# Performance work log

Measured on AMD Instinct MI355X. Metric: run time of the kernel, lower is better.

The kernel has to match this reference:

```python
import math
import jax, jax.numpy as jnp
from jax import lax
import numpy as np

D_MODEL = 1024
BATCH = 1
SEQ = 16384
DEPTH = 4
DEC_BATCH = 8
DEC_SEQ = 2048

GRID_W = 64
HEAD_DIM = 64
A_HEADS = 4
A_KV_HEADS = 2
B_HEADS = 4
B_KV_HEADS = 2
WINDOW = 128
BAND_BLOCK = 128
C_HEADS = 4
C_NOPE = 64
C_ROPE = 32
C_V = 64
C_Q_LORA = 384
C_KV_LORA = 256
D_HEADS = 4
D_HEAD_DIM = 32
N_BRANCH = 4
BRANCH_W = 256
D_FF = 2816
Q_BLOCK = 128
ROPE_THETA = 10000.0
EPS = 1e-6
NEG_BIG = -1e30
PROJ_SIZES = (A_HEADS * HEAD_DIM, A_KV_HEADS * HEAD_DIM, A_KV_HEADS * HEAD_DIM,
              B_HEADS * HEAD_DIM, B_KV_HEADS * HEAD_DIM, B_KV_HEADS * HEAD_DIM,
              C_Q_LORA, C_KV_LORA, C_ROPE,
              2 * D_HEADS * D_HEAD_DIM, 2 * D_HEADS * D_HEAD_DIM, 2 * D_HEADS * D_HEAD_DIM,
              N_BRANCH * D_MODEL)
PROJ_COLS = sum(PROJ_SIZES)


def rms_norm(x, g):
    xf = x.astype(jnp.float32)
    y = xf * lax.rsqrt(jnp.mean(xf * xf, axis=-1, keepdims=True) + EPS)
    return (y * g.astype(jnp.float32)).astype(x.dtype)


def rope_cos_sin(pos, dim):
    inv = 1.0 / (ROPE_THETA ** (jnp.arange(0, dim, 2, dtype=jnp.float32) / dim))
    ang = pos[:, None] * inv[None, :]
    ang = jnp.concatenate([ang, ang], axis=-1)
    return jnp.cos(ang), jnp.sin(ang)


def rotate_half(x):
    x1, x2 = jnp.split(x, 2, axis=-1)
    return jnp.concatenate([-x2, x1], axis=-1)


def apply_rope(x, cos, sin):
    c = cos[:, None, :].astype(x.dtype)
    s = sin[:, None, :].astype(x.dtype)
    return x * c + rotate_half(x) * s


def axial_rope(x, row_cs, col_cs):
    half = x.shape[-1] // 2
    return jnp.concatenate([apply_rope(x[..., :half], *row_cs),
                            apply_rope(x[..., half:], *col_cs)], axis=-1)


def sweep_query_blocks(fn, q):
    b, s = q.shape[0], q.shape[1]
    nb = s // Q_BLOCK
    qb = jnp.moveaxis(q.reshape((b, nb, Q_BLOCK) + q.shape[2:]), 1, 0)
    out = jnp.moveaxis(lax.map(fn, qb), 0, 1)
    return out.reshape((b, s) + out.shape[3:])


def dense_gqa(q, k, v, scale):
    def block(qb):
        s = jnp.einsum('bqhgd,bkhd->bhgqk', qb, k).astype(jnp.float32) * scale
        p = jax.nn.softmax(s, axis=-1).astype(v.dtype)
        return jnp.einsum('bhgqk,bkhd->bqhgd', p, v)
    return sweep_query_blocks(block, q)


def banded_sink_gqa(q, k, v, sink, scale):
    b, s, hkv, g, d = q.shape
    nb = s // BAND_BLOCK
    qb = q.reshape(b, nb, BAND_BLOCK, hkv, g, d)
    pad = ((0, 0), (BAND_BLOCK, BAND_BLOCK), (0, 0), (0, 0))
    kp = jnp.pad(k, pad).reshape(b, nb + 2, BAND_BLOCK, hkv, d)
    vp = jnp.pad(v, pad).reshape(b, nb + 2, BAND_BLOCK, hkv, v.shape[-1])
    kw = jnp.concatenate([kp[:, :-2], kp[:, 1:-1], kp[:, 2:]], axis=2)
    vw = jnp.concatenate([vp[:, :-2], vp[:, 1:-1], vp[:, 2:]], axis=2)
    sc = jnp.einsum('bnqhgd,bnkhd->bnhgqk', qb, kw).astype(jnp.float32) * scale
    qpos = jnp.arange(BAND_BLOCK)[:, None]
    kpos = jnp.arange(3 * BAND_BLOCK)[None, :] - BAND_BLOCK
    in_window = jnp.abs(kpos - qpos) <= WINDOW
    abs_k = jnp.arange(nb)[:, None] * BAND_BLOCK + kpos
    in_range = (abs_k >= 0) & (abs_k < s)
    valid = in_window[None, :, :] & in_range[:, None, :]
    sc = jnp.where(valid[None, :, None, None, :, :], sc, NEG_BIG)
    sink_col = jnp.broadcast_to(sink.reshape(hkv, g)[None, None, :, :, None, None].astype(jnp.float32),
                                sc.shape[:-1] + (1,))
    p = jax.nn.softmax(jnp.concatenate([sc, sink_col], axis=-1), axis=-1)[..., :-1]
    o = jnp.einsum('bnhgqk,bnkhd->bnqhgd', p.astype(v.dtype), vw)
    return o.reshape(b, s, hkv, g, v.shape[-1])


def differential_attention(q, k, v, lam, scale):
    def block(qb):
        sc = jnp.einsum('bqhcd,bkhcd->bhcqk', qb, k).astype(jnp.float32) * scale
        p = jax.nn.softmax(sc, axis=-1)
        a = (p[:, :, 0] - lam * p[:, :, 1]).astype(v.dtype)
        return jnp.einsum('bhqk,bkhd->bqhd', a, v)
    return sweep_query_blocks(block, q)


def swiglu(x, wi, wo):
    gate, up = jnp.split(x @ wi, 2, axis=-1)
    return (jax.nn.silu(gate) * up) @ wo


def token_mixing(xn, w_in, a_qk_g, b_sink, c_q_g, c_kv_g, c_w_uq, c_w_ukv,
                 d_lam, d_sub_g, w_branch, w_out, lambda_init, ropes):
    row_cs, col_cs, rope64, rope32 = ropes
    b, s, _ = xn.shape
    proj = xn @ w_in
    offs = np.cumsum(PROJ_SIZES)[:-1].tolist()
    (aq, ak, av, bq, bk, bv, cq, ckv, ckpe, dq, dk, dv, gl) = jnp.split(proj, offs, axis=-1)

    aq = axial_rope(rms_norm(aq.reshape(b, s, A_HEADS, HEAD_DIM), a_qk_g[0]), row_cs, col_cs)
    ak = axial_rope(rms_norm(ak.reshape(b, s, A_KV_HEADS, HEAD_DIM), a_qk_g[1]), row_cs, col_cs)
    av = av.reshape(b, s, A_KV_HEADS, HEAD_DIM)
    oa = dense_gqa(aq.reshape(b, s, A_KV_HEADS, A_HEADS // A_KV_HEADS, HEAD_DIM), ak, av,
                   HEAD_DIM ** -0.5)

    bq = apply_rope(bq.reshape(b, s, B_HEADS, HEAD_DIM), *rope64)
    bk = apply_rope(bk.reshape(b, s, B_KV_HEADS, HEAD_DIM), *rope64)
    bv = bv.reshape(b, s, B_KV_HEADS, HEAD_DIM)
    ob = banded_sink_gqa(bq.reshape(b, s, B_KV_HEADS, B_HEADS // B_KV_HEADS, HEAD_DIM), bk, bv,
                         b_sink, HEAD_DIM ** -0.5)

    cqh = (rms_norm(cq, c_q_g) @ c_w_uq).reshape(b, s, C_HEADS, C_NOPE + C_ROPE)
    q_nope, q_pe = cqh[..., :C_NOPE], apply_rope(cqh[..., C_NOPE:], *rope32)
    kvh = (rms_norm(ckv, c_kv_g) @ c_w_ukv).reshape(b, s, C_HEADS, C_NOPE + C_V)
    k_nope, cv = kvh[..., :C_NOPE], kvh[..., C_NOPE:]
    k_pe = apply_rope(ckpe.reshape(b, s, 1, C_ROPE), *rope32)
    cq_full = jnp.concatenate([q_nope, q_pe], axis=-1)
    ck_full = jnp.concatenate([k_nope, jnp.broadcast_to(k_pe, (b, s, C_HEADS, C_ROPE))], axis=-1)
    oc = dense_gqa(cq_full[:, :, :, None, :], ck_full, cv, (C_NOPE + C_ROPE) ** -0.5)

    dq = apply_rope(dq.reshape(b, s, 2 * D_HEADS, D_HEAD_DIM), *rope32).reshape(b, s, D_HEADS, 2, D_HEAD_DIM)
    dk = apply_rope(dk.reshape(b, s, 2 * D_HEADS, D_HEAD_DIM), *rope32).reshape(b, s, D_HEADS, 2, D_HEAD_DIM)
    dv = dv.reshape(b, s, D_HEADS, 2 * D_HEAD_DIM)
    lf = d_lam.astype(jnp.float32)
    lam = jnp.exp(jnp.sum(lf[0] * lf[1])) - jnp.exp(jnp.sum(lf[2] * lf[3])) + lambda_init
    od = differential_attention(dq, dk, dv, lam, D_HEAD_DIM ** -0.5)
    od = rms_norm(od, d_sub_g) * (1.0 - lambda_init)

    branches = jnp.stack([oa.reshape(b, s, BRANCH_W), ob.reshape(b, s, BRANCH_W),
                          oc.reshape(b, s, BRANCH_W), od.reshape(b, s, BRANCH_W)], axis=2)
    gates = jax.nn.sigmoid(gl.reshape(b, s, N_BRANCH, D_MODEL))
    merged = jnp.sum(gates * jnp.einsum('bsnc,ncd->bsnd', branches, w_branch), axis=2)
    return merged @ w_out


def run_trunk(x, norm_g, w_in, a_qk_norm, b_sink, c_q_norm, c_kv_norm, c_w_uq, c_w_ukv,
              d_lambda, d_subln, w_branch, w_out, ffn_wi, ffn_wo):
    s = x.shape[1]
    rows = s // GRID_W
    row = jnp.repeat(jnp.arange(rows, dtype=jnp.float32), GRID_W)
    col = jnp.tile(jnp.arange(GRID_W, dtype=jnp.float32), rows)
    pos = jnp.arange(s, dtype=jnp.float32)
    ropes = (rope_cos_sin(row, HEAD_DIM // 2), rope_cos_sin(col, HEAD_DIM // 2),
             rope_cos_sin(pos, HEAD_DIM), rope_cos_sin(pos, C_ROPE))
    for l in range(DEPTH):
        g = norm_g[l]
        lambda_init = 0.8 - 0.6 * math.exp(-0.3 * l)
        x = x + 0.5 * rms_norm(swiglu(rms_norm(x, g[0]), ffn_wi[l, 0], ffn_wo[l, 0]), g[1])
        mix = token_mixing(rms_norm(x, g[2]), w_in[l], a_qk_norm[l], b_sink[l], c_q_norm[l],
                           c_kv_norm[l], c_w_uq[l], c_w_ukv[l], d_lambda[l], d_subln[l],
                           w_branch[l], w_out[l], lambda_init, ropes)
        x = x + rms_norm(mix, g[3])
        x = x + 0.5 * rms_norm(swiglu(rms_norm(x, g[4]), ffn_wi[l, 1], ffn_wo[l, 1]), g[5])
    return x


def setup_inputs(seed: int = 0) -> dict:
    key = jax.random.key(seed)
    ks = jax.random.split(key, 17)
    f32 = jnp.float32
    nrm = lambda k, shp, sc: jax.random.normal(k, shp, f32) * sc
    return {
        "x_prompt": nrm(ks[0], (BATCH, SEQ, D_MODEL), 1.0),
        "x_sample": nrm(ks[1], (DEC_BATCH, DEC_SEQ, D_MODEL), 1.0),
        "norm_g": 1.0 + nrm(ks[2], (DEPTH, 6, D_MODEL), 0.05),
        "w_in": nrm(ks[3], (DEPTH, D_MODEL, PROJ_COLS), D_MODEL ** -0.5),
        "a_qk_norm": 1.0 + nrm(ks[4], (DEPTH, 2, HEAD_DIM), 0.05),
        "b_sink": nrm(ks[5], (DEPTH, B_HEADS), 0.5),
        "c_q_norm": 1.0 + nrm(ks[6], (DEPTH, C_Q_LORA), 0.05),
        "c_kv_norm": 1.0 + nrm(ks[7], (DEPTH, C_KV_LORA), 0.05),
        "c_w_uq": nrm(ks[8], (DEPTH, C_Q_LORA, C_HEADS * (C_NOPE + C_ROPE)), C_Q_LORA ** -0.5),
        "c_w_ukv": nrm(ks[9], (DEPTH, C_KV_LORA, C_HEADS * (C_NOPE + C_V)), C_KV_LORA ** -0.5),
        "d_lambda": nrm(ks[10], (DEPTH, 4, D_HEAD_DIM), 0.1),
        "d_subln": 1.0 + nrm(ks[11], (DEPTH, 2 * D_HEAD_DIM), 0.05),
        "w_branch": nrm(ks[12], (DEPTH, N_BRANCH, BRANCH_W, D_MODEL), BRANCH_W ** -0.5),
        "w_out": nrm(ks[13], (DEPTH, D_MODEL, D_MODEL), D_MODEL ** -0.5),
        "ffn_wi": nrm(ks[14], (DEPTH, 2, D_MODEL, 2 * D_FF), D_MODEL ** -0.5),
        "ffn_wo": nrm(ks[15], (DEPTH, 2, D_FF, D_MODEL), D_FF ** -0.5),
    }


def reference(x_prompt, x_sample, norm_g, w_in, a_qk_norm, b_sink, c_q_norm, c_kv_norm,
              c_w_uq, c_w_ukv, d_lambda, d_subln, w_branch, w_out, ffn_wi, ffn_wo):
    y_prompt = run_trunk(x_prompt, norm_g, w_in, a_qk_norm, b_sink, c_q_norm, c_kv_norm,
                         c_w_uq, c_w_ukv, d_lambda, d_subln, w_branch, w_out, ffn_wi, ffn_wo)
    y_sample = run_trunk(x_sample, norm_g, w_in, a_qk_norm, b_sink, c_q_norm, c_kv_norm,
                         c_w_uq, c_w_ukv, d_lambda, d_subln, w_branch, w_out, ffn_wi, ffn_wo)
    return (y_prompt, y_sample)
```

## Files before the change

kernel.hip:

```cpp
#include <hip/hip_runtime.h>
#include <hip/hip_cooperative_groups.h>
#include <cstdio>
#include <cstdint>
#include <type_traits>
namespace cg = cooperative_groups;

#ifndef MULTI_LAUNCH
#define MULTI_LAUNCH 0
#endif

#define DI __device__ __forceinline__
typedef unsigned short u16;
typedef __attribute__((ext_vector_type(8))) short bf16x8;
typedef __attribute__((ext_vector_type(16))) float f32x16;
typedef __attribute__((ext_vector_type(2))) float f32x2_t;
typedef __attribute__((ext_vector_type(2))) __bf16 bf16x2_t;

constexpr int T = 32768;
constexpr int DM = 1024;
constexpr int DFF = 2816;
constexpr int NPROJ = 6560;
constexpr int SEQ0 = 16384;
constexpr int DSEQ = 2048;
constexpr float EPS = 1e-6f;
constexpr int NTHR = 512;
constexpr int LSTR = 72;
constexpr int SMEM_BYTES = 2 * 2 * 256 * LSTR * 2;

constexpr size_t W_WI = 0;
constexpr size_t W_WO = W_WI + 2ull * 5632 * 1024;
constexpr size_t W_WIN = W_WO + 2ull * 1024 * 2816;
constexpr size_t W_WUQ = W_WIN + 6656ull * 1024;
constexpr size_t W_WUKV = W_WUQ + 512ull * 384;
constexpr size_t W_WB = W_WUKV + 512ull * 256;
constexpr size_t W_WOUT = W_WB + 1024ull * 1024;
constexpr size_t W_TOTAL = W_WOUT + 1024ull * 1024;

constexpr size_t OFF_W = 0;
constexpr size_t OFF_XN = OFF_W + W_TOTAL * 2;
constexpr size_t OFF_R2 = OFF_XN + (size_t)T * 1024 * 2;
constexpr size_t OFF_QKV = OFF_R2 + (size_t)T * 4096 * 2;
constexpr size_t OFF_SS = OFF_QKV + (size_t)T * 3456 * 2;
constexpr size_t OFF_R64 = OFF_SS + (size_t)T * 20 * 4;
constexpr size_t OFF_R32 = OFF_R64 + 16384ull * 32 * 8;
constexpr size_t OFF_DS = OFF_R32 + 16384ull * 16 * 8;
constexpr size_t WS_NEEDED = OFF_DS + (size_t)T * 256 * 4;

constexpr size_t Q_QA = 0;
constexpr size_t Q_KA = (size_t)T * 256;
constexpr size_t Q_VTA = (size_t)T * 384;
constexpr size_t Q_QB = (size_t)T * 512;
constexpr size_t Q_KB = (size_t)T * 768;
constexpr size_t Q_VTB = (size_t)T * 896;
constexpr size_t Q_CQ = (size_t)T * 1024;
constexpr size_t Q_CKV = (size_t)T * 1408;
constexpr size_t Q_QC = (size_t)T * 1664;
constexpr size_t Q_KC = (size_t)T * 2048;
constexpr size_t Q_VTC = (size_t)T * 2432;
constexpr size_t Q_QD = (size_t)T * 2688;
constexpr size_t Q_KD = (size_t)T * 2944;
constexpr size_t Q_VTD = (size_t)T * 3200;
constexpr size_t Q_MERGED = 0;
constexpr size_t Q_Y = (size_t)T * 1024;

struct Params {
  const float* x_prompt; const float* x_sample; const float* norm_g; const float* w_in;
  const float* a_qk_norm; const float* b_sink; const float* c_q_norm; const float* c_kv_norm;
  const float* c_w_uq; const float* c_w_ukv; const float* d_lambda; const float* d_subln;
  const float* w_branch; const float* w_out; const float* ffn_wi; const float* ffn_wo;
  float* out; char* ws;
  int phase_lo; int phase_hi; int coop; int pad0;
};

DI unsigned pk2(float a, float b) {
  f32x2_t v = {a, b};
  bf16x2_t r = __builtin_convertvector(v, bf16x2_t);
  return __builtin_bit_cast(unsigned, r);
}
DI u16 f2bf(float a) { return (u16)(pk2(a, 0.f) & 0xffffu); }
DI float bf2f(unsigned bits16) { return __uint_as_float(bits16 << 16); }
DI int crow(int v, int h) { return (v & 3) + 8 * (v >> 2) + 4 * h; }
DI int pos_of(int tok) { return tok < SEQ0 ? tok : ((tok - SEQ0) & (DSEQ - 1)); }
#define MFMA32(a, b, c) __builtin_amdgcn_mfma_f32_32x32x16_bf16((a), (b), (c), 0, 0, 0)

typedef __attribute__((ext_vector_type(4))) unsigned u32x4;
DI u32x4 gld16(const void* p) { u32x4 r; asm volatile("global_load_dwordx4 %0, %1, off" : "=v"(r) : "v"(p)); return r; }
DI void wait_vm0(u32x4& a) { asm volatile("s_waitcnt vmcnt(0)" : "+v"(a) :: "memory"); }
DI void wait_vm0(u32x4& a, u32x4& b) { asm volatile("s_waitcnt vmcnt(0)" : "+v"(a), "+v"(b) :: "memory"); }
DI void wait_vm0(u32x4& a, u32x4& b, u32x4& c) { asm volatile("s_waitcnt vmcnt(0)" : "+v"(a), "+v"(b), "+v"(c) :: "memory"); }
DI void wait_vm0(u32x4& a, u32x4& b, u32x4& c, u32x4& d) { asm volatile("s_waitcnt vmcnt(0)" : "+v"(a), "+v"(b), "+v"(c), "+v"(d) :: "memory"); }
DI int opaque_tid() { int t = threadIdx.x; asm volatile("" : "+v"(t)); return t; }
DI float wave_sum(float v) {
#pragma unroll
  for (int m = 32; m >= 1; m >>= 1) v += __shfl_xor(v, m);
  return v;
}

DI void rope32_blk(f32x16& a, const float2* __restrict__ tab, int h) {
#pragma unroll
  for (int v = 0; v < 8; ++v) {
    float2 cs = tab[crow(v, h)];
    float x1 = a[v], x2 = a[v + 8];
    a[v] = x1 * cs.x - x2 * cs.y;
    a[v + 8] = x2 * cs.x + x1 * cs.y;
  }
// ... 7 lines not shown
    a1[v] = x2 * cs.x + x1 * cs.y;
  }
}
DI void store_rows(u16* __restrict__ base, int ld, int col0, const f32x16& a, int tok, int h) {
#pragma unroll
  for (int vq = 0; vq < 4; ++vq) {
    uint2 pk;
    pk.x = pk2(a[4 * vq], a[4 * vq + 1]);
    pk.y = pk2(a[4 * vq + 2], a[4 * vq + 3]);
    *(uint2*)(base + (size_t)tok * ld + col0 + 8 * vq + 4 * h) = pk;
  }
}
DI void store_T(u16* __restrict__ base, int row0, const f32x16& a, int tok, int h) {
  const int tp = (tok & ~12) | ((tok & 4) << 1) | ((tok & 8) >> 1);
#pragma unroll
  for (int v = 0; v < 16; ++v) base[(size_t)(row0 + crow(v, h)) * T + tp] = f2bf(a[v]);
}

enum { M_FFNUP = 0, M_Y = 1, M_PROJ = 2, M_CUQ = 3, M_CUKV = 4, M_MERGE = 5, M_GATE = 6 };

template <int MODE, int NJ>
DI void gemm_epilogue(f32x16 (&acc)[2][NJ], int fbase, int tbase, int r, int h, const Params& P, int layer) {
  char* ws = P.ws;
  u16* qkv = (u16*)(ws + OFF_QKV);
  const float2* R64 = (const float2*)(ws + OFF_R64);
  const float2* R32 = (const float2*)(ws + OFF_R32);
  float* SS = (float*)(ws + OFF_SS);
  if constexpr (MODE == M_FFNUP) {
    u16* H = (u16*)(ws + OFF_R2);
    const int hf0 = (fbase >> 6) * 32;
#pragma unroll
    for (int j = 0; j < NJ; ++j) {
      const int tok = tbase + j * 32 + r;
      f32x16 o;
#pragma unroll
      for (int v = 0; v < 16; ++v) {
        float g = acc[0][j][v], u = acc[1][j][v];
        o[v] = g / (1.f + __expf(-g)) * u;
      }
      store_rows(H, DFF, hf0, o, tok, h);
    }
  } else if constexpr (MODE == M_Y) {
    float* Y = (float*)(qkv + Q_Y);
#pragma unroll
    for (int j = 0; j < NJ; ++j) {
      const int tok = tbase + j * 32 + r;
#pragma unroll
      for (int i = 0; i < 2; ++i)
#pragma unroll
        for (int vq = 0; vq < 4; ++vq) {
          float4 o = {acc[i][j][4 * vq], acc[i][j][4 * vq + 1], acc[i][j][4 * vq + 2], acc[i][j][4 * vq + 3]};
          *(float4*)(Y + (size_t)tok * DM + fbase + i * 32 + 8 * vq + 4 * h) = o;
        }
    }
  } else if constexpr (MODE == M_PROJ) {
    if (fbase < 384) {
      const bool isK = fbase >= 256;
      const float* g = P.a_qk_norm + layer * 128 + (isK ? 64 : 0);
      u16* dst = qkv + (isK ? Q_KA : Q_QA);
      const int ld = isK ? 128 : 256;
      const int c0 = isK ? fbase - 256 : fbase;
      float gv[2][16];
#pragma unroll
      for (int i = 0; i < 2; ++i)
#pragma unroll
        for (int v = 0; v < 16; ++v) gv[i][v] = g[i * 32 + crow(v, h)];
#pragma unroll
// ... 90 lines not shown
        const int pos = pos_of(tok);
        rope32_blk(acc[0][j], R32 + (size_t)pos * 16, h);
#pragma unroll
        for (int hd = 0; hd < 4; ++hd) store_rows(qkv + Q_KC, 384, hd * 96 + 64, acc[0][j], tok, h);
      }
    }
  } else if constexpr (MODE == M_GATE) {
    u16* G = (u16*)(ws + OFF_R2);
#pragma unroll
    for (int j = 0; j < NJ; ++j) {
      const int tok = tbase + j * 32 + r;
#pragma unroll
      for (int i = 0; i < 2; ++i) {
        f32x16 o;
#pragma unroll
        for (int v = 0; v < 16; ++v) o[v] = 1.f / (1.f + __expf(-acc[i][j][v]));
        store_rows(G, 4096, fbase + i * 32, o, tok, h);
      }
    }
  } else if constexpr (MODE == M_CUQ) {
    if (fbase >= 384) return;
#pragma unroll
    for (int j = 0; j < NJ; ++j) {
      const int tok = tbase + j * 32 + r;
      const int pos = pos_of(tok);
      float ss = 0.f;
#pragma unroll
      for (int b = 0; b < 12; ++b) ss += SS[(size_t)tok * 20 + b];
      const float rs = rsqrtf(ss * (1.f / 384.f) + EPS);
#pragma unroll
      for (int i = 0; i < 2; ++i) {
        const int blk = (fbase >> 5) + i;
// ... 13 lines not shown
      const float rs = rsqrtf(ss * (1.f / 256.f) + EPS);
#pragma unroll
      for (int i = 0; i < 2; ++i) {
        const int blk = (fbase >> 5) + i;
        const int hd = blk >> 2, q = blk & 3;
#pragma unroll
        for (int v = 0; v < 16; ++v) acc[i][j][v] *= rs;
        if (q < 2) store_rows(qkv + Q_KC, 384, hd * 96 + q * 32, acc[i][j], tok, h);
        else store_T(qkv + Q_VTC, hd * 64 + (q - 2) * 32, acc[i][j], tok, h);
      }
    }
  } else if constexpr (MODE == M_MERGE) {
#pragma unroll
    for (int j = 0; j < NJ; ++j) {
      const int tok = tbase + j * 32 + r;
      store_rows(qkv + Q_MERGED, 1024, fbase, acc[0][j], tok, h);
      store_rows(qkv + Q_MERGED, 1024, fbase + 32, acc[1][j], tok, h);
    }
  }
}

template <int MODE, int NJ>
DI void gemm_tile(const u16* __restrict__ Wt, const u16* __restrict__ X, int ldx, int K, int f0, int t0, char* smem,
                  const Params& P, int layer) {
  constexpr int XROWS = NJ * 64;
  u16* sW = (u16*)smem;
  u16* sX = sW + 2 * 256 * LSTR;
  const int tid = opaque_tid(), lane = tid & 63, wave = tid >> 6, r = lane & 31, h = lane >> 5;
  const int wf = wave & 3, wt = wave >> 2;
  f32x16 acc[2][NJ];
  f32x16 tot[2][MODE == M_MERGE ? NJ : 1];
#pragma unroll
  for (int i = 0; i < 2; ++i)
#pragma unroll
    for (int j = 0; j < NJ; ++j)
#pragma unroll
      for (int v = 0; v < 16; ++v) acc[i][j][v] = 0.f;
  if constexpr (MODE == M_MERGE) {
#pragma unroll
    for (int i = 0; i < 2; ++i)
#pragma unroll
      for (int j = 0; j < NJ; ++j)
#pragma unroll
        for (int v = 0; v < 16; ++v) tot[i][j][v] = 0.f;
  }
  const int nk = K >> 6;
  u32x4 wreg[4], xreg[NJ];
  const int crow_ = tid >> 3, ccol = (tid & 7) * 8;
  const u16* wp = Wt + (size_t)(f0 + crow_) * K + ccol;
  const u16* xp = X + (size_t)(t0 + crow_) * ldx + ccol;

  auto gload = [&](int kt) {
#pragma unroll
    for (int i = 0; i < 4; ++i) wreg[i] = gld16(wp + (size_t)(i * 64) * K + kt * 64);
#pragma unroll
    for (int i = 0; i < NJ; ++i) xreg[i] = gld16(xp + (size_t)(i * 64) * ldx + kt * 64);
  };
  auto sstore = [&](int buf) {
    wait_vm0(wreg[0], wreg[1], wreg[2], wreg[3]);
    if constexpr (NJ == 4) wait_vm0(xreg[0], xreg[1], xreg[2], xreg[3]);
    else wait_vm0(xreg[0], xreg[1]);
#pragma unroll
    for (int i = 0; i < 4; ++i) *(u32x4*)(sW + (buf * 256 + i * 64 + crow_) * LSTR + ccol) = wreg[i];
#pragma unroll
    for (int i = 0; i < NJ; ++i) *(u32x4*)(sX + (buf * XROWS + i * 64 + crow_) * LSTR + ccol) = xreg[i];
  };
  const int fbase = f0 + wf * 64, tbase = t0 + wt * (NJ * 32);

  gload(0);
  sstore(0);
  __syncthreads();
  for (int kt = 0; kt < nk; ++kt) {
    const int buf = kt & 1;
    if (kt + 1 < nk) gload(kt + 1);
    const u16* aW = sW + (buf * 256 + wf * 64 + r) * LSTR + h * 8;
    const u16* aX = sX + (buf * XROWS + wt * (NJ * 32) + r) * LSTR + h * 8;
#pragma unroll
    for (int ks = 0; ks < 4; ++ks) {
      bf16x8 wfrag[2], xfrag[NJ];
#pragma unroll
      for (int i = 0; i < 2; ++i) wfrag[i] = *(const bf16x8*)(aW + i * 32 * LSTR + ks * 16);
#pragma unroll
      for (int j = 0; j < NJ; ++j) xfrag[j] = *(const bf16x8*)(aX + j * 32 * LSTR + ks * 16);
#pragma unroll
      for (int i = 0; i < 2; ++i)
#pragma unroll
        for (int j = 0; j < NJ; ++j) acc[i][j] = MFMA32(wfrag[i], xfrag[j], acc[i][j]);
    }
    if constexpr (MODE == M_MERGE) {
      if ((kt & 3) == 3) {
        const int br = kt >> 2;
        const u16* G = (const u16*)(P.ws + OFF_R2);
#pragma unroll
        for (int j = 0; j < NJ; ++j) {
          const int tok = tbase + j * 32 + r;
#pragma unroll
          for (int i = 0; i < 2; ++i)
#pragma unroll
            for (int vq = 0; vq < 4; ++vq) {
              uint2 gp = *(const uint2*)(G + (size_t)tok * 4096 + br * 1024 + fbase + i * 32 + 8 * vq + 4 * h);
              tot[i][j][4 * vq + 0] += bf2f(gp.x & 0xffffu) * acc[i][j][4 * vq + 0];
              tot[i][j][4 * vq + 1] += bf2f(gp.x >> 16) * acc[i][j][4 * vq + 1];
              tot[i][j][4 * vq + 2] += bf2f(gp.y & 0xffffu) * acc[i][j][4 * vq + 2];
              tot[i][j][4 * vq + 3] += bf2f(gp.y >> 16) * acc[i][j][4 * vq + 3];
              acc[i][j][4 * vq + 0] = 0.f; acc[i][j][4 * vq + 1] = 0.f;
              acc[i][j][4 * vq + 2] = 0.f; acc[i][j][4 * vq + 3] = 0.f;
            }
        }
      }
    }
    if (kt + 1 < nk) sstore(buf ^ 1);
    __syncthreads();
  }
  if constexpr (MODE == M_MERGE) gemm_epilogue<MODE, NJ>(tot, fbase, tbase, r, h, P, layer);
  else gemm_epilogue<MODE, NJ>(acc, fbase, tbase, r, h, P, layer);
}

template <int MODE, int NJ>
DI void gemm_phase(const u16* Wt, const u16* X, int ldx, int K, int nF, char* smem, const Params& P, int layer) {
  constexpr int TT = NJ * 64;
  const int nT = T / TT;
  const int ntiles = nF * nT;
  for (int idx = blockIdx.x; idx < ntiles; idx += gridDim.x) {
    const int tt_lo = idx & 15;
    const int rest = idx >> 4;
    const int ft = rest % nF;
    const int tt = (rest / nF) * 16 + tt_lo;
    gemm_tile<MODE, NJ>(Wt, X, ldx, K, ft * 256, tt * TT, smem, P, layer);
  }
}

template <int DQK, int NCOMP, bool BAND, int EPI>
DI void attn_item(const u16* __restrict__ Q, int ldq, const u16* __restrict__ Kp, int ldk, const u16* __restrict__ Vt,
                  int qtok0, int kbeg, int kend, float sc_l2, float sink_l2, float lam, float onorm,
                  const float* __restrict__ subg, u16* __restrict__ O, float* __restrict__ DS, char* smem) {
  constexpr int DC = DQK / NCOMP;
  constexpr int KS = DC / 16;
  constexpr int KEYS = (NCOMP == 1) ? 128 : 64;
  constexpr int KSTR = DQK + 8, VSTR = KEYS + 8;
  constexpr int KCH = DQK / 8, VCH = KEYS / 8;
  constexpr int NKC = KEYS * KCH / NTHR, NVC = 64 * VCH / NTHR;
  constexpr int KSLOT = KEYS * KSTR, VSLOT = 64 * VSTR;
  u16* sK = (u16*)smem;
// ... 20 lines not shown
  }

  const u16* kg[NKC]; int kso[NKC];
#pragma unroll
  for (int i = 0; i < NKC; ++i) {
    const int c = tid + i * NTHR;
    const int row = c / KCH, cc = c % KCH;
    kg[i] = Kp + (size_t)(kbeg + row) * ldk + cc * 8;
    kso[i] = row * KSTR + cc * 8;
  }
  const u16* vg[NVC]; int vso[NVC];
#pragma unroll
  for (int i = 0; i < NVC; ++i) {
    const int c = tid + i * NTHR;
    const int row = c / VCH, cc = c % VCH;
    vg[i] = Vt + (size_t)row * T + kbeg + cc * 8;
    vso[i] = row * VSTR + cc * 8;
  }
  u32x4 kreg[NKC], vreg[NVC];
  auto loadK = [&](int t) {
#pragma unroll
    for (int i = 0; i < NKC; ++i) kreg[i] = gld16(kg[i] + (size_t)t * KEYS * ldk);
  };
  auto loadV = [&](int t) {
#pragma unroll
    for (int i = 0; i < NVC; ++i) vreg[i] = gld16(vg[i] + t * KEYS);
  };
  auto waitK = [&]() {
    if constexpr (NKC == 1) wait_vm0(kreg[0]);
    else if constexpr (NKC == 2) wait_vm0(kreg[0], kreg[1]);
    else wait_vm0(kreg[0], kreg[1], kreg[2]);
  };
  auto waitV = [&]() {
    if constexpr (NVC == 1) wait_vm0(vreg[0]);
    else wait_vm0(vreg[0], vreg[1]);
  };
  auto storeK = [&](int slot) {
#pragma unroll
    for (int i = 0; i < NKC; ++i) *(u32x4*)(sK + slot * KSLOT + kso[i]) = kreg[i];
  };
  auto storeV = [&](int slot) {
// ... 163 lines not shown
          Oa[0][d][4 * vq] = a0; Oa[0][d][4 * vq + 1] = a1; Oa[0][d][4 * vq + 2] = a2; Oa[0][d][4 * vq + 3] = a3;
          ss += a0 * a0 + a1 * a1 + a2 * a2 + a3 * a3;
        }
      ss += __shfl_xor(ss, 32);
      const float rs = rsqrtf(ss * (1.f / 64.f) + EPS) * onorm;
#pragma unroll
      for (int d = 0; d < 2; ++d)
#pragma unroll
        for (int v = 0; v < 16; ++v) Oa[0][d][v] *= rs * subg[d * 32 + crow(v, h)];
    } else {
#pragma unroll
      for (int d = 0; d < 2; ++d)
#pragma unroll
        for (int v = 0; v < 16; ++v) Oa[0][d][v] *= inv[0];
    }
    store_rows(O, 1024, 0, Oa[0][0], qtok, h);
    store_rows(O, 1024, 32, Oa[0][1], qtok, h);
  }
  __syncthreads();
}

DI void attn_phase(const Params& P, int layer, char* smem) {
  char* ws = P.ws;
  u16* qkv = (u16*)(ws + OFF_QKV);
  u16* BR = (u16*)(ws + OFF_XN);
  const float L2E = 1.4426950408889634f;
  const float lambda_init = 0.8f - 0.6f * __expf(-0.3f * (float)layer);
  float lam;
  {
    const float* dl = P.d_lambda + layer * 128;
    float s1 = 0.f, s2 = 0.f;
    for (int i = 0; i < 32; ++i) { s1 += dl[i] * dl[32 + i]; s2 += dl[64 + i] * dl[96 + i]; }
// ... 49 lines not shown
                 const float* __restrict__ gnext, bool from_inputs) {
  const int tid = opaque_tid();
  const int lane = tid & 63, wave = tid >> 6;
  u16* XN = (u16*)(P.ws + OFF_XN);
  for (int tok = blockIdx.x * 8 + wave; tok < T; tok += gridDim.x * 8) {
    const float* xs = from_inputs ? (tok < SEQ0 ? P.x_prompt + (size_t)tok * DM : P.x_sample + (size_t)(tok - SEQ0) * DM)
                                  : P.out + (size_t)tok * DM;
    float4 x[4];
#pragma unroll
    for (int i = 0; i < 4; ++i) x[i] = *(const float4*)(xs + (i * 64 + lane) * 4);
    if (Y) {
      float4 y[4];
      float ss = 0.f;
#pragma unroll
      for (int i = 0; i < 4; ++i) {
        y[i] = *(const float4*)(Y + (size_t)tok * DM + (i * 64 + lane) * 4);
        ss += y[i].x * y[i].x + y[i].y * y[i].y + y[i].z * y[i].z + y[i].w * y[i].w;
      }
      ss = wave_sum(ss);
      const float rs = rsqrtf(ss * (1.f / 1024.f) + EPS) * coef;
#pragma unroll
      for (int i = 0; i < 4; ++i) {
        float4 g = *(const float4*)(gpost + (i * 64 + lane) * 4);
        x[i].x += y[i].x * rs * g.x; x[i].y += y[i].y * rs * g.y;
        x[i].z += y[i].z * rs * g.z; x[i].w += y[i].w * rs * g.w;
      }
    }
#pragma unroll
    for (int i = 0; i < 4; ++i) *(float4*)(P.out + (size_t)tok * DM + (i * 64 + lane) * 4) = x[i];
    if (gnext) {
      float ss = 0.f;
#pragma unroll
      for (int i = 0; i < 4; ++i) ss += x[i].x * x[i].x + x[i].y * x[i].y + x[i].z * x[i].z + x[i].w * x[i].w;
      ss = wave_sum(ss);
      const float rs = rsqrtf(ss * (1.f / 1024.f) + EPS);
#pragma unroll
      for (int i = 0; i < 4; ++i) {
        float4 g = *(const float4*)(gnext + (i * 64 + lane) * 4);
        uint2 pk;
        pk.x = pk2(x[i].x * rs * g.x, x[i].y * rs * g.y);
        pk.y = pk2(x[i].z * rs * g.z, x[i].w * rs * g.w);
        *(uint2*)(XN + (size_t)tok * DM + (i * 64 + lane) * 4) = pk;
      }
    }
  }
}

DI int colmap(int mode, int n, int nsrc) {
  if (mode == 1) { return ((n >> 5) & 1) * DFF + (n >> 6) * 32 + (n & 31); }
  if (mode == 2) {
    if (n < 1664) return n;
    if (n < 2432) return n + 32;
    if (n < 2464) return n - 2432 + 1664;
    if (n < 2560) return -1;
    return n - 96;
  }
  return n < nsrc ? n : -1;
}
DI void conv_job(u16* __restrict__ dst, const float* __restrict__ src, int Nd, int K, int lds, int mode,
                 const float* __restrict__ kscale) {
  const int total = Nd * (K >> 3);
  const int gthreads = gridDim.x * NTHR;
  for (int idx = blockIdx.x * NTHR + opaque_tid(); idx < total; idx += gthreads) {
    const int n = idx % Nd, k8 = idx / Nd;
    const int col = colmap(mode, n, lds);
    float v[8];
#pragma unroll
    for (int j = 0; j < 8; ++j) {
      float x = 0.f;
      if (col >= 0) {
        x = src[(size_t)(k8 * 8 + j) * lds + col];
        if (kscale) x *= kscale[k8 * 8 + j];
      }
      v[j] = x;
    }
    uint4 pk = {pk2(v[0], v[1]), pk2(v[2], v[3]), pk2(v[4], v[5]), pk2(v[6], v[7])};
    *(uint4*)(dst + (size_t)n * K + k8 * 8) = pk;
  }
}
DI void convert_layer(const Params& P, int l) {
  u16* W = (u16*)(P.ws + OFF_W);
  for (int s = 0; s < 2; ++s) {
    conv_job(W + W_WI + (size_t)s * 5632 * 1024, P.ffn_wi + ((size_t)l * 2 + s) * 1024 * 5632, 5632, 1024, 5632, 1, nullptr);
    conv_job(W + W_WO + (size_t)s * 1024 * 2816, P.ffn_wo + ((size_t)l * 2 + s) * 2816 * 1024, 1024, 2816, 1024, 0, nullptr);
  }
  conv_job(W + W_WIN, P.w_in + (size_t)l * 1024 * NPROJ, 6656, 1024, NPROJ, 2, nullptr);
  conv_job(W + W_WUQ, P.c_w_uq + (size_t)l * 384 * 384, 512, 384, 384, 0, P.c_q_norm + l * 384);
  conv_job(W + W_WUKV, P.c_w_ukv + (size_t)l * 256 * 512, 512, 256, 512, 0, P.c_kv_norm + l * 256);
  conv_job(W + W_WB, P.w_branch + (size_t)l * 1024 * 1024, 1024, 1024, 1024, 0, nullptr);
  conv_job(W + W_WOUT, P.w_out + (size_t)l * 1024 * 1024, 1024, 1024, 1024, 0, nullptr);
}
DI void rope_tables(const Params& P) {
  float2* R64 = (float2*)(P.ws + OFF_R64);
  float2* R32 = (float2*)(P.ws + OFF_R32);
  const int gthreads = gridDim.x * NTHR;
  for (int idx = blockIdx.x * NTHR + opaque_tid(); idx < 16384 * 48; idx += gthreads) {
    int pos, f; double base; float2* dst;
    if (idx < 16384 * 32) { pos = idx >> 5; f = idx & 31; base = 0.7498942093324559; dst = R64 + idx; }
    else { const int i2 = idx - 16384 * 32; pos = i2 >> 4; f = i2 & 15; base = 0.5623413251903491; dst = R32 + i2; }
    double inv = 1.0;
    for (int k = 0; k < f; ++k) inv *= base;
    const float ang = (float)pos * (float)inv;
    double tr = (double)ang * 0.15915494309189535;
    tr -= rint(tr);
    const float tf = (float)tr;
    *dst = make_float2(__builtin_amdgcn_cosf(tf), __builtin_amdgcn_sinf(tf));
  }
}

__global__ void __launch_bounds__(NTHR) mega(Params P) {
  extern __shared__ __attribute__((aligned(16))) char smem[];
  cg::grid_group grid = cg::this_grid();
  int phase = 0;
#define ACTIVE() (phase >= P.phase_lo && phase < P.phase_hi)
#define SEAM() do { ++phase; if (P.coop) grid.sync(); } while (0)
  u16* W = (u16*)(P.ws + OFF_W);
  u16* XN = (u16*)(P.ws + OFF_XN);
  u16* R2 = (u16*)(P.ws + OFF_R2);
  u16* qkv = (u16*)(P.ws + OFF_QKV);
  const float* Y = (const float*)(qkv + Q_Y);

  if (ACTIVE()) {
    rope_tables(P);
    convert_layer(P, 0);
    ew_phase(P, nullptr, 0.f, nullptr, P.norm_g, true);
  }
  SEAM();
  for (int l = 0; l < 4; ++l) {
    const float* g = P.norm_g + (size_t)l * 6 * DM;
    if (ACTIVE()) gemm_phase<M_FFNUP, 4>(W + W_WI, XN, DM, DM, 22, smem, P, l);
    SEAM();
    if (ACTIVE()) gemm_phase<M_Y, 4>(W + W_WO, R2, DFF, DFF, 4, smem, P, l);
    SEAM();
    if (ACTIVE()) ew_phase(P, Y, 0.5f, g + DM, g + 2 * DM, false);
    SEAM();
    if (ACTIVE()) {
      gemm_phase<M_PROJ, 2>(W + W_WIN, XN, DM, DM, 10, smem, P, l);
      gemm_phase<M_GATE, 4>(W + W_WIN + 2560ull * 1024, XN, DM, DM, 16, smem, P, l);
    }
    SEAM();
    if (ACTIVE()) {
      gemm_phase<M_CUQ, 4>(W + W_WUQ, qkv + Q_CQ, 384, 384, 2, smem, P, l);
      gemm_phase<M_CUKV, 4>(W + W_WUKV, qkv + Q_CKV, 256, 256, 2, smem, P, l);
    }
    SEAM();
    if (ACTIVE()) attn_phase(P, l, smem);
    SEAM();
    if (ACTIVE()) gemm_phase<M_MERGE, 2>(W + W_WB, XN, DM, DM, 4, smem, P, l);
    SEAM();
    if (ACTIVE()) gemm_phase<M_Y, 4>(W + W_WOUT, qkv + Q_MERGED, DM, DM, 4, smem, P, l);
    SEAM();
    if (ACTIVE()) ew_phase(P, Y, 1.0f, g + 3 * DM, g + 4 * DM, false);
    SEAM();
    if (ACTIVE()) gemm_phase<M_FFNUP, 4>(W + W_WI + 5632ull * 1024, XN, DM, DM, 22, smem, P, l);
    SEAM();
    if (ACTIVE()) gemm_phase<M_Y, 4>(W + W_WO + 1024ull * 2816, R2, DFF, DFF, 4, smem, P, l);
    SEAM();
    if (ACTIVE()) {
      ew_phase(P, Y, 0.5f, g + 5 * DM, l < 3 ? g + 6 * DM : nullptr, false);
      if (l < 3) convert_layer(P, l + 1);
    }
    SEAM();
  }
}

constexpr int N_PHASES = 1 + 12 * 4;

extern "C" void kernel_launch(void* const* d_in, const int* in_sizes, int n_in, void* d_out, int out_size, void* d_ws,
                              size_t ws_size, hipStream_t stream) {
  static int grid_blocks = 0;
  if (!grid_blocks) {
// ... 30 lines not shown
```

Before: 18.60 ms.

## Pad GEMM row strides, deepen load pipeline, tile V layout, use fast sigmoid

Row strides of weights and activations are padded (1024→1088, 2816→2880, gate 4096→4160, Y 1024→1040) to avoid channel/bank conflicts. The GEMM mainloop now uses two register buffers with partial vmcnt waits, so two k-tiles of global loads are in flight, and it addresses them with scalar-base plus vector-offset loads. The transposed V buffers are stored in 128-token × 64-row tiles so attention V loads are contiguous. Sigmoid/SiLU switch to exp2 and rcp intrinsics, and waves_per_eu(2,2) is added to the kernel. The trade is more workspace memory, higher register pressure and slightly less precise activations.

```diff
diff --git a/kernel.hip b/kernel.hip
--- a/kernel.hip
+++ b/kernel.hip
@@ -19,6 +19,10 @@
 constexpr int T = 32768;
 constexpr int DM = 1024;
 constexpr int DFF = 2816;
+constexpr int KP1 = 1088;
+constexpr int KP2 = 2880;
+constexpr int GP = 4160;
+constexpr int YP = 1040;
 constexpr int NPROJ = 6560;
 constexpr int SEQ0 = 16384;
 constexpr int DSEQ = 2048;
@@ -28,18 +32,18 @@
 constexpr int SMEM_BYTES = 2 * 2 * 256 * LSTR * 2;
 
 constexpr size_t W_WI = 0;
-constexpr size_t W_WO = W_WI + 2ull * 5632 * 1024;
-constexpr size_t W_WIN = W_WO + 2ull * 1024 * 2816;
-constexpr size_t W_WUQ = W_WIN + 6656ull * 1024;
+constexpr size_t W_WO = W_WI + 2ull * 5632 * KP1;
+constexpr size_t W_WIN = W_WO + 2ull * 1024 * KP2;
+constexpr size_t W_WUQ = W_WIN + 6656ull * KP1;
 constexpr size_t W_WUKV = W_WUQ + 512ull * 384;
 constexpr size_t W_WB = W_WUKV + 512ull * 256;
-constexpr size_t W_WOUT = W_WB + 1024ull * 1024;
-constexpr size_t W_TOTAL = W_WOUT + 1024ull * 1024;
+constexpr size_t W_WOUT = W_WB + 1024ull * KP1;
+constexpr size_t W_TOTAL = W_WOUT + 1024ull * KP1;
 
 constexpr size_t OFF_W = 0;
 constexpr size_t OFF_XN = OFF_W + W_TOTAL * 2;
-constexpr size_t OFF_R2 = OFF_XN + (size_t)T * 1024 * 2;
-constexpr size_t OFF_QKV = OFF_R2 + (size_t)T * 4096 * 2;
+constexpr size_t OFF_R2 = OFF_XN + (size_t)T * KP1 * 2;
+constexpr size_t OFF_QKV = OFF_R2 + (size_t)T * GP * 2;
 constexpr size_t OFF_SS = OFF_QKV + (size_t)T * 3456 * 2;
 constexpr size_t OFF_R64 = OFF_SS + (size_t)T * 20 * 4;
 constexpr size_t OFF_R32 = OFF_R64 + 16384ull * 32 * 8;
@@ -61,7 +65,7 @@
 constexpr size_t Q_KD = (size_t)T * 2944;
 constexpr size_t Q_VTD = (size_t)T * 3200;
 constexpr size_t Q_MERGED = 0;
-constexpr size_t Q_Y = (size_t)T * 1024;
+constexpr size_t Q_Y = (size_t)T * KP1;
 
 struct Params {
   const float* x_prompt; const float* x_sample; const float* norm_g; const float* w_in;
@@ -89,6 +93,13 @@
 DI void wait_vm0(u32x4& a, u32x4& b) { asm volatile("s_waitcnt vmcnt(0)" : "+v"(a), "+v"(b) :: "memory"); }
 DI void wait_vm0(u32x4& a, u32x4& b, u32x4& c) { asm volatile("s_waitcnt vmcnt(0)" : "+v"(a), "+v"(b), "+v"(c) :: "memory"); }
 DI void wait_vm0(u32x4& a, u32x4& b, u32x4& c, u32x4& d) { asm volatile("s_waitcnt vmcnt(0)" : "+v"(a), "+v"(b), "+v"(c), "+v"(d) :: "memory"); }
+DI u32x4 gld16s(unsigned voff, const void* sbase) { u32x4 r; asm volatile("global_load_dwordx4 %0, %1, %2" : "=v"(r) : "v"(voff), "s"(sbase)); return r; }
+#define DEF_WAIT8(name, cnt) DI void name(u32x4& a, u32x4& b, u32x4& c, u32x4& d, u32x4& e, u32x4& f, u32x4& g, u32x4& h) { asm volatile("s_waitcnt vmcnt(" #cnt ")" : "+v"(a), "+v"(b), "+v"(c), "+v"(d), "+v"(e), "+v"(f), "+v"(g), "+v"(h) :: "memory"); }
+#define DEF_WAIT6(name, cnt) DI void name(u32x4& a, u32x4& b, u32x4& c, u32x4& d, u32x4& e, u32x4& f) { asm volatile("s_waitcnt vmcnt(" #cnt ")" : "+v"(a), "+v"(b), "+v"(c), "+v"(d), "+v"(e), "+v"(f) :: "memory"); }
+DEF_WAIT8(wait8_vm8, 8)
+DEF_WAIT8(wait8_vm0, 0)
+DEF_WAIT6(wait6_vm6, 6)
+DEF_WAIT6(wait6_vm0, 0)
 DI int opaque_tid() { int t = threadIdx.x; asm volatile("" : "+v"(t)); return t; }
 DI float wave_sum(float v) {
 #pragma unroll
@@ -126,7 +137,7 @@
 DI void store_T(u16* __restrict__ base, int row0, const f32x16& a, int tok, int h) {
   const int tp = (tok & ~12) | ((tok & 4) << 1) | ((tok & 8) >> 1);
 #pragma unroll
-  for (int v = 0; v < 16; ++v) base[(size_t)(row0 + crow(v, h)) * T + tp] = f2bf(a[v]);
+  for (int v = 0; v < 16; ++v) base[(size_t)((row0 + crow(v, h)) >> 6) * 64 * T + (size_t)(tp >> 7) * 8192 + ((row0 + crow(v, h)) & 63) * 128 + (tp & 127)] = f2bf(a[v]);
 }
 
 enum { M_FFNUP = 0, M_Y = 1, M_PROJ = 2, M_CUQ = 3, M_CUKV = 4, M_MERGE = 5, M_GATE = 6 };
@@ -148,9 +159,9 @@
 #pragma unroll
       for (int v = 0; v < 16; ++v) {
         float g = acc[0][j][v], u = acc[1][j][v];
-        o[v] = g / (1.f + __expf(-g)) * u;
-      }
-      store_rows(H, DFF, hf0, o, tok, h);
+        o[v] = g * __builtin_amdgcn_rcpf(1.f + __builtin_amdgcn_exp2f(-1.4426950408889634f * g)) * u;
+      }
+      store_rows(H, KP2, hf0, o, tok, h);
     }
   } else if constexpr (MODE == M_Y) {
     float* Y = (float*)(qkv + Q_Y);
@@ -162,7 +173,7 @@
 #pragma unroll
         for (int vq = 0; vq < 4; ++vq) {
           float4 o = {acc[i][j][4 * vq], acc[i][j][4 * vq + 1], acc[i][j][4 * vq + 2], acc[i][j][4 * vq + 3]};
-          *(float4*)(Y + (size_t)tok * DM + fbase + i * 32 + 8 * vq + 4 * h) = o;
+          *(float4*)(Y + (size_t)tok * YP + fbase + i * 32 + 8 * vq + 4 * h) = o;
         }
     }
   } else if constexpr (MODE == M_PROJ) {
@@ -283,8 +294,8 @@
       for (int i = 0; i < 2; ++i) {
         f32x16 o;
 #pragma unroll
-        for (int v = 0; v < 16; ++v) o[v] = 1.f / (1.f + __expf(-acc[i][j][v]));
-        store_rows(G, 4096, fbase + i * 32, o, tok, h);
+        for (int v = 0; v < 16; ++v) o[v] = __builtin_amdgcn_rcpf(1.f + __builtin_amdgcn_exp2f(-1.4426950408889634f * acc[i][j][v]));
+        store_rows(G, GP, fbase + i * 32, o, tok, h);
       }
     }
   } else if constexpr (MODE == M_CUQ) {
@@ -328,14 +339,14 @@
 #pragma unroll
     for (int j = 0; j < NJ; ++j) {
       const int tok = tbase + j * 32 + r;
-      store_rows(qkv + Q_MERGED, 1024, fbase, acc[0][j], tok, h);
-      store_rows(qkv + Q_MERGED, 1024, fbase + 32, acc[1][j], tok, h);
+      store_rows(qkv + Q_MERGED, KP1, fbase, acc[0][j], tok, h);
+      store_rows(qkv + Q_MERGED, KP1, fbase + 32, acc[1][j], tok, h);
     }
   }
 }
 
 template <int MODE, int NJ>
-DI void gemm_tile(const u16* __restrict__ Wt, const u16* __restrict__ X, int ldx, int K, int f0, int t0, char* smem,
+DI void gemm_tile(const u16* __restrict__ Wt, int ldw, const u16* __restrict__ X, int ldx, int K, int f0, int t0, char* smem,
                   const Params& P, int layer) {
   constexpr int XROWS = NJ * 64;
   u16* sW = (u16*)smem;
@@ -359,34 +370,33 @@
         for (int v = 0; v < 16; ++v) tot[i][j][v] = 0.f;
   }
   const int nk = K >> 6;
-  u32x4 wreg[4], xreg[NJ];
+  u32x4 wA[4], xA[NJ], wB[4], xB[NJ];
   const int crow_ = tid >> 3, ccol = (tid & 7) * 8;
-  const u16* wp = Wt + (size_t)(f0 + crow_) * K + ccol;
-  const u16* xp = X + (size_t)(t0 + crow_) * ldx + ccol;
-
-  auto gload = [&](int kt) {
-#pragma unroll
-    for (int i = 0; i < 4; ++i) wreg[i] = gld16(wp + (size_t)(i * 64) * K + kt * 64);
-#pragma unroll
-    for (int i = 0; i < NJ; ++i) xreg[i] = gld16(xp + (size_t)(i * 64) * ldx + kt * 64);
-  };
-  auto sstore = [&](int buf) {
-    wait_vm0(wreg[0], wreg[1], wreg[2], wreg[3]);
-    if constexpr (NJ == 4) wait_vm0(xreg[0], xreg[1], xreg[2], xreg[3]);
-    else wait_vm0(xreg[0], xreg[1]);
-#pragma unroll
-    for (int i = 0; i < 4; ++i) *(u32x4*)(sW + (buf * 256 + i * 64 + crow_) * LSTR + ccol) = wreg[i];
-#pragma unroll
-    for (int i = 0; i < NJ; ++i) *(u32x4*)(sX + (buf * XROWS + i * 64 + crow_) * LSTR + ccol) = xreg[i];
-  };
+  const unsigned voffW = (unsigned)(crow_ * ldw + ccol) * 2u, voffX = (unsigned)(crow_ * ldx + ccol) * 2u;
+  const char* wbase = (const char*)(Wt + (size_t)f0 * ldw);
+  const char* xbase = (const char*)(X + (size_t)t0 * ldx);
   const int fbase = f0 + wf * 64, tbase = t0 + wt * (NJ * 32);
-
-  gload(0);
-  sstore(0);
-  __syncthreads();
-  for (int kt = 0; kt < nk; ++kt) {
-    const int buf = kt & 1;
-    if (kt + 1 < nk) gload(kt + 1);
+  const int ldsW = crow_ * LSTR + ccol;
+
+#define GEMM_GLOAD(WR, XR, kt_)                                                                                          \
+  do {                                                                                                                   \
+    _Pragma("unroll") for (int i = 0; i < 4; ++i) WR[i] = gld16s(voffW, wbase + ((size_t)(i * 64) * ldw + (kt_) * 64) * 2);  \
+    _Pragma("unroll") for (int i = 0; i < NJ; ++i) XR[i] = gld16s(voffX, xbase + ((size_t)(i * 64) * ldx + (kt_) * 64) * 2); \
+  } while (0)
+#define GEMM_SSTORE(WR, XR, buf_, more_)                                                                                 \
+  do {                                                                                                                   \
+    if constexpr (NJ == 4) {                                                                                             \
+      if constexpr (more_) wait8_vm8(WR[0], WR[1], WR[2], WR[3], XR[0], XR[1], XR[2], XR[3]);                            \
+      else wait8_vm0(WR[0], WR[1], WR[2], WR[3], XR[0], XR[1], XR[2], XR[3]);                                            \
+    } else {                                                                                                             \
+      if constexpr (more_) wait6_vm6(WR[0], WR[1], WR[2], WR[3], XR[0], XR[1]);                                          \
+      else wait6_vm0(WR[0], WR[1], WR[2], WR[3], XR[0], XR[1]);                                                          \
+    }                                                                                                                    \
+    _Pragma("unroll") for (int i = 0; i < 4; ++i) *(u32x4*)(sW + ((buf_) * 256 + i * 64) * LSTR + ldsW) = WR[i];         \
+    _Pragma("unroll") for (int i = 0; i < NJ; ++i) *(u32x4*)(sX + ((buf_) * XROWS + i * 64) * LSTR + ldsW) = XR[i];      \
+  } while (0)
+
+  auto compute = [&](int buf, int kt) {
     const u16* aW = sW + (buf * 256 + wf * 64 + r) * LSTR + h * 8;
     const u16* aX = sX + (buf * XROWS + wt * (NJ * 32) + r) * LSTR + h * 8;
 #pragma unroll
@@ -412,7 +422,7 @@
           for (int i = 0; i < 2; ++i)
 #pragma unroll
             for (int vq = 0; vq < 4; ++vq) {
-              uint2 gp = *(const uint2*)(G + (size_t)tok * 4096 + br * 1024 + fbase + i * 32 + 8 * vq + 4 * h);
+              uint2 gp = *(const uint2*)(G + (size_t)tok * GP + br * 1024 + fbase + i * 32 + 8 * vq + 4 * h);
               tot[i][j][4 * vq + 0] += bf2f(gp.x & 0xffffu) * acc[i][j][4 * vq + 0];
               tot[i][j][4 * vq + 1] += bf2f(gp.x >> 16) * acc[i][j][4 * vq + 1];
               tot[i][j][4 * vq + 2] += bf2f(gp.y & 0xffffu) * acc[i][j][4 * vq + 2];
@@ -423,15 +433,33 @@
         }
       }
     }
-    if (kt + 1 < nk) sstore(buf ^ 1);
+  };
+
+  GEMM_GLOAD(wA, xA, 0);
+  GEMM_GLOAD(wB, xB, 1);
+  GEMM_SSTORE(wA, xA, 0, true);
+  __syncthreads();
+  for (int kt = 0; kt < nk - 2; kt += 2) {
+    GEMM_GLOAD(wA, xA, kt + 2);
+    compute(0, kt);
+    GEMM_SSTORE(wB, xB, 1, true);
     __syncthreads();
-  }
+    GEMM_GLOAD(wB, xB, kt + 3);
+    compute(1, kt + 1);
+    GEMM_SSTORE(wA, xA, 0, true);
+    __syncthreads();
+  }
+  compute(0, nk - 2);
+  GEMM_SSTORE(wB, xB, 1, false);
+  __syncthreads();
+  compute(1, nk - 1);
+  __syncthreads();
   if constexpr (MODE == M_MERGE) gemm_epilogue<MODE, NJ>(tot, fbase, tbase, r, h, P, layer);
   else gemm_epilogue<MODE, NJ>(acc, fbase, tbase, r, h, P, layer);
 }
 
 template <int MODE, int NJ>
-DI void gemm_phase(const u16* Wt, const u16* X, int ldx, int K, int nF, char* smem, const Params& P, int layer) {
+DI void gemm_phase(const u16* Wt, int ldw, const u16* X, int ldx, int K, int nF, char* smem, const Params& P, int layer) {
   constexpr int TT = NJ * 64;
   const int nT = T / TT;
   const int ntiles = nF * nT;
@@ -440,7 +468,7 @@
     const int rest = idx >> 4;
     const int ft = rest % nF;
     const int tt = (rest / nF) * 16 + tt_lo;
-    gemm_tile<MODE, NJ>(Wt, X, ldx, K, ft * 256, tt * TT, smem, P, layer);
+    gemm_tile<MODE, NJ>(Wt, ldw, X, ldx, K, ft * 256, tt * TT, smem, P, layer);
   }
 }
 
@@ -491,7 +519,7 @@
   for (int i = 0; i < NVC; ++i) {
     const int c = tid + i * NTHR;
     const int row = c / VCH, cc = c % VCH;
-    vg[i] = Vt + (size_t)row * T + kbeg + cc * 8;
+    vg[i] = Vt + (size_t)(kbeg >> 7) * 8192 + row * 128 + cc * 8;
     vso[i] = row * VSTR + cc * 8;
   }
   u32x4 kreg[NKC], vreg[NVC];
@@ -501,7 +529,7 @@
   };
   auto loadV = [&](int t) {
 #pragma unroll
-    for (int i = 0; i < NVC; ++i) vreg[i] = gld16(vg[i] + t * KEYS);
+    for (int i = 0; i < NVC; ++i) vreg[i] = gld16(vg[i] + (size_t)t * 8192);
   };
   auto waitK = [&]() {
     if constexpr (NKC == 1) wait_vm0(kreg[0]);
@@ -695,8 +723,8 @@
 #pragma unroll
         for (int v = 0; v < 16; ++v) Oa[0][d][v] *= inv[0];
     }
-    store_rows(O, 1024, 0, Oa[0][0], qtok, h);
-    store_rows(O, 1024, 32, Oa[0][1], qtok, h);
+    store_rows(O, KP1, 0, Oa[0][0], qtok, h);
+    store_rows(O, KP1, 32, Oa[0][1], qtok, h);
   }
   __syncthreads();
 }
@@ -776,7 +804,7 @@
       float ss = 0.f;
 #pragma unroll
       for (int i = 0; i < 4; ++i) {
-        y[i] = *(const float4*)(Y + (size_t)tok * DM + (i * 64 + lane) * 4);
+        y[i] = *(const float4*)(Y + (size_t)tok * YP + (i * 64 + lane) * 4);
         ss += y[i].x * y[i].x + y[i].y * y[i].y + y[i].z * y[i].z + y[i].w * y[i].w;
       }
       ss = wave_sum(ss);
@@ -802,7 +830,7 @@
         uint2 pk;
         pk.x = pk2(x[i].x * rs * g.x, x[i].y * rs * g.y);
         pk.y = pk2(x[i].z * rs * g.z, x[i].w * rs * g.w);
-        *(uint2*)(XN + (size_t)tok * DM + (i * 64 + lane) * 4) = pk;
+        *(uint2*)(XN + (size_t)tok * KP1 + (i * 64 + lane) * 4) = pk;
       }
     }
   }
@@ -819,7 +847,7 @@
   }
   return n < nsrc ? n : -1;
 }
-DI void conv_job(u16* __restrict__ dst, const float* __restrict__ src, int Nd, int K, int lds, int mode,
+DI void conv_job(u16* __restrict__ dst, int ldd, const float* __restrict__ src, int Nd, int K, int lds, int mode,
                  const float* __restrict__ kscale) {
   const int total = Nd * (K >> 3);
   const int gthreads = gridDim.x * NTHR;
@@ -837,20 +865,20 @@
       v[j] = x;
     }
     uint4 pk = {pk2(v[0], v[1]), pk2(v[2], v[3]), pk2(v[4], v[5]), pk2(v[6], v[7])};
-    *(uint4*)(dst + (size_t)n * K + k8 * 8) = pk;
+    *(uint4*)(dst + (size_t)n * ldd + k8 * 8) = pk;
   }
 }
 DI void convert_layer(const Params& P, int l) {
   u16* W = (u16*)(P.ws + OFF_W);
   for (int s = 0; s < 2; ++s) {
-    conv_job(W + W_WI + (size_t)s * 5632 * 1024, P.ffn_wi + ((size_t)l * 2 + s) * 1024 * 5632, 5632, 1024, 5632, 1, nullptr);
-    conv_job(W + W_WO + (size_t)s * 1024 * 2816, P.ffn_wo + ((size_t)l * 2 + s) * 2816 * 1024, 1024, 2816, 1024, 0, nullptr);
-  }
-  conv_job(W + W_WIN, P.w_in + (size_t)l * 1024 * NPROJ, 6656, 1024, NPROJ, 2, nullptr);
-  conv_job(W + W_WUQ, P.c_w_uq + (size_t)l * 384 * 384, 512, 384, 384, 0, P.c_q_norm + l * 384);
-  conv_job(W + W_WUKV, P.c_w_ukv + (size_t)l * 256 * 512, 512, 256, 512, 0, P.c_kv_norm + l * 256);
-  conv_job(W + W_WB, P.w_branch + (size_t)l * 1024 * 1024, 1024, 1024, 1024, 0, nullptr);
-  conv_job(W + W_WOUT, P.w_out + (size_t)l * 1024 * 1024, 1024, 1024, 1024, 0, nullptr);
+    conv_job(W + W_WI + (size_t)s * 5632 * KP1, KP1, P.ffn_wi + ((size_t)l * 2 + s) * 1024 * 5632, 5632, 1024, 5632, 1, nullptr);
+    conv_job(W + W_WO + (size_t)s * 1024 * KP2, KP2, P.ffn_wo + ((size_t)l * 2 + s) * 2816 * 1024, 1024, 2816, 1024, 0, nullptr);
+  }
+  conv_job(W + W_WIN, KP1, P.w_in + (size_t)l * 1024 * NPROJ, 6656, 1024, NPROJ, 2, nullptr);
+  conv_job(W + W_WUQ, 384, P.c_w_uq + (size_t)l * 384 * 384, 512, 384, 384, 0, P.c_q_norm + l * 384);
+  conv_job(W + W_WUKV, 256, P.c_w_ukv + (size_t)l * 256 * 512, 512, 256, 512, 0, P.c_kv_norm + l * 256);
+  conv_job(W + W_WB, KP1, P.w_branch + (size_t)l * 1024 * 1024, 1024, 1024, 1024, 0, nullptr);
+  conv_job(W + W_WOUT, KP1, P.w_out + (size_t)l * 1024 * 1024, 1024, 1024, 1024, 0, nullptr);
 }
 DI void rope_tables(const Params& P) {
   float2* R64 = (float2*)(P.ws + OFF_R64);
@@ -870,7 +898,7 @@
   }
 }
 
-__global__ void __launch_bounds__(NTHR) mega(Params P) {
+__global__ void __launch_bounds__(NTHR) __attribute__((amdgpu_waves_per_eu(2, 2))) mega(Params P) {
   extern __shared__ __attribute__((aligned(16))) char smem[];
   cg::grid_group grid = cg::this_grid();
   int phase = 0;
@@ -890,33 +918,33 @@
   SEAM();
   for (int l = 0; l < 4; ++l) {
     const float* g = P.norm_g + (size_t)l * 6 * DM;
-    if (ACTIVE()) gemm_phase<M_FFNUP, 4>(W + W_WI, XN, DM, DM, 22, smem, P, l);
-    SEAM();
-    if (ACTIVE()) gemm_phase<M_Y, 4>(W + W_WO, R2, DFF, DFF, 4, smem, P, l);
+    if (ACTIVE()) gemm_phase<M_FFNUP, 4>(W + W_WI, KP1, XN, KP1, DM, 22, smem, P, l);
+    SEAM();
+    if (ACTIVE()) gemm_phase<M_Y, 4>(W + W_WO, KP2, R2, KP2, DFF, 4, smem, P, l);
     SEAM();
     if (ACTIVE()) ew_phase(P, Y, 0.5f, g + DM, g + 2 * DM, false);
     SEAM();
     if (ACTIVE()) {
-      gemm_phase<M_PROJ, 2>(W + W_WIN, XN, DM, DM, 10, smem, P, l);
-      gemm_phase<M_GATE, 4>(W + W_WIN + 2560ull * 1024, XN, DM, DM, 16, smem, P, l);
+      gemm_phase<M_PROJ, 2>(W + W_WIN, KP1, XN, KP1, DM, 10, smem, P, l);
+      gemm_phase<M_GATE, 4>(W + W_WIN + 2560ull * KP1, KP1, XN, KP1, DM, 16, smem, P, l);
     }
     SEAM();
     if (ACTIVE()) {
-      gemm_phase<M_CUQ, 4>(W + W_WUQ, qkv + Q_CQ, 384, 384, 2, smem, P, l);
-      gemm_phase<M_CUKV, 4>(W + W_WUKV, qkv + Q_CKV, 256, 256, 2, smem, P, l);
+      gemm_phase<M_CUQ, 4>(W + W_WUQ, 384, qkv + Q_CQ, 384, 384, 2, smem, P, l);
+      gemm_phase<M_CUKV, 4>(W + W_WUKV, 256, qkv + Q_CKV, 256, 256, 2, smem, P, l);
     }
     SEAM();
     if (ACTIVE()) attn_phase(P, l, smem);
     SEAM();
-    if (ACTIVE()) gemm_phase<M_MERGE, 2>(W + W_WB, XN, DM, DM, 4, smem, P, l);
-    SEAM();
-    if (ACTIVE()) gemm_phase<M_Y, 4>(W + W_WOUT, qkv + Q_MERGED, DM, DM, 4, smem, P, l);
+    if (ACTIVE()) gemm_phase<M_MERGE, 2>(W + W_WB, KP1, XN, KP1, DM, 4, smem, P, l);
+    SEAM();
+    if (ACTIVE()) gemm_phase<M_Y, 4>(W + W_WOUT, KP1, qkv + Q_MERGED, KP1, DM, 4, smem, P, l);
     SEAM();
     if (ACTIVE()) ew_phase(P, Y, 1.0f, g + 3 * DM, g + 4 * DM, false);
     SEAM();
-    if (ACTIVE()) gemm_phase<M_FFNUP, 4>(W + W_WI + 5632ull * 1024, XN, DM, DM, 22, smem, P, l);
-    SEAM();
-    if (ACTIVE()) gemm_phase<M_Y, 4>(W + W_WO + 1024ull * 2816, R2, DFF, DFF, 4, smem, P, l);
+    if (ACTIVE()) gemm_phase<M_FFNUP, 4>(W + W_WI + 5632ull * KP1, KP1, XN, KP1, DM, 22, smem, P, l);
+    SEAM();
+    if (ACTIVE()) gemm_phase<M_Y, 4>(W + W_WO + 1024ull * KP2, KP2, R2, KP2, DFF, 4, smem, P, l);
     SEAM();
     if (ACTIVE()) {
       ew_phase(P, Y, 0.5f, g + 5 * DM, l < 3 ? g + 6 * DM : nullptr, false);
```

New measurement: 18.22 ms. 2.1% less time.
